# Performance work log

Hardware: AMD Instinct MI355X
Metric: run time of the kernel (lower is better)

## Reference

```python
"""Two-layer hybrid decoder trunk (causal), all SEQ positions at once.

Layer 0 (even): RMSNorm -> ONE combined input projection whose columns are
partitioned between two parallel head groups:
  A: chunked gMLP spatial gating (16 channel groups, causal 128x128 position
     mixing inside each 128-position chunk), widened by a SiLU gate path,
  B: Mamba-2 SSD (32 heads x 64, 4 B/C groups, state 128, causal depthwise
     conv on x/B/C, chunked scan, SiLU-gated grouped RMSNorm),
  branch outputs concatenated -> ONE output projection -> residual add.
Layer 1 (odd): RMSNorm -> one projection to q1/q2, k1/k2, v and a SiLU gate ->
  differential attention (16 heads, ALiBi on both softmax maps, learned lambda,
  per-head RMSNorm * (1 - lambda_init)) -> gate -> output projection -> residual.
Final RMSNorm.

Input x: (BATCH, SEQ, D_MODEL) float32. Output: (BATCH, SEQ, D_MODEL).
"""
import math
import jax, jax.numpy as jnp
from jax import lax

D_MODEL = 2048
BATCH = 8
SEQ = 2048
DEPTH = 2

CHUNK = 128
NORM_EPS = 1e-5

GMLP_WIDTH = D_MODEL
GMLP_GROUPS = 16
GMLP_GROUP_DIM = GMLP_WIDTH // GMLP_GROUPS
SSD_WIDTH = D_MODEL
SSD_HEAD_DIM = 64
SSD_HEADS = SSD_WIDTH // SSD_HEAD_DIM
SSD_GROUPS = 4
SSD_STATE = 128
SSD_CONV = 4
SSD_BC_DIM = SSD_GROUPS * SSD_STATE
SSD_CONV_DIM = SSD_WIDTH + 2 * SSD_BC_DIM
EVEN_MIX = GMLP_WIDTH + SSD_WIDTH
EVEN_SPLITS = (2 * GMLP_WIDTH,
               3 * GMLP_WIDTH,
               3 * GMLP_WIDTH + SSD_WIDTH,
               3 * GMLP_WIDTH + SSD_WIDTH + SSD_CONV_DIM)
EVEN_IN = EVEN_SPLITS[-1] + SSD_HEADS

DIFF_HEADS = 16
DIFF_HEAD_DIM = 64
DIFF_V_DIM = 2 * DIFF_HEAD_DIM
DIFF_WIDTH = DIFF_HEADS * DIFF_V_DIM
ODD_IN = 4 * DIFF_WIDTH


def rms_norm(x, g):
    xf = x.astype(jnp.float32)
    y = xf * lax.rsqrt(jnp.mean(xf * xf, axis=-1, keepdims=True) + NORM_EPS)
    return (y * g.astype(jnp.float32)).astype(x.dtype)


def layer_norm(x, g, b):
    xf = x.astype(jnp.float32)
    mu = jnp.mean(xf, axis=-1, keepdims=True)
    var = jnp.mean(jnp.square(xf - mu), axis=-1, keepdims=True)
    y = (xf - mu) * lax.rsqrt(var + NORM_EPS)
    return (y * g.astype(jnp.float32) + b.astype(jnp.float32)).astype(x.dtype)


def gated_group_rms_norm(y, z, g, n_groups):
    yz = y.astype(jnp.float32) * jax.nn.silu(z.astype(jnp.float32))
    shp = yz.shape
    yz = yz.reshape(shp[:-1] + (n_groups, shp[-1] // n_groups))
    yz = yz * lax.rsqrt(jnp.mean(yz * yz, axis=-1, keepdims=True) + NORM_EPS)
    return (yz.reshape(shp) * g.astype(jnp.float32)).astype(z.dtype)


def causal_depthwise_conv(x, w, bias):
    k = w.shape[0]
    out = lax.conv_general_dilated(
        x, w[:, None, :].astype(x.dtype), window_strides=(1,),
        padding=((k - 1, 0),), dimension_numbers=('NWC', 'WIO', 'NWC'),
        feature_group_count=x.shape[-1])
    return out + bias.astype(x.dtype)


def ssd_chunked_scan(x, dt, a, bmat, cmat):
    """Mamba-2 SSD. x: (b,L,H,P); dt: (b,L,H) f32; a: (H,) f32 (negative);
    bmat, cmat: (b,L,G,N). Head h uses group h // (H // G). Returns (b,L,H,P) f32."""
    b, L, H, P = x.shape
    G, N = bmat.shape[2], bmat.shape[3]
    R = H // G
    nc = L // CHUNK
    xdt = (x.astype(jnp.float32) * dt[..., None]).reshape(b, nc, CHUNK, G, R, P)
    adt = (dt * a).reshape(b, nc, CHUNK, G, R)
    a_cum = jnp.cumsum(adt, axis=2)
    bm = bmat.astype(jnp.float32).reshape(b, nc, CHUNK, G, N)
    cm = cmat.astype(jnp.float32).reshape(b, nc, CHUNK, G, N)
    causal = jnp.tril(jnp.ones((CHUNK, CHUNK), dtype=bool))
    seg = a_cum[:, :, :, None] - a_cum[:, :, None, :]
    decay = jnp.exp(jnp.where(causal[None, None, :, :, None, None], seg, -jnp.inf))
    cb = jnp.einsum('bclgn,bcsgn->bclsg', cm, bm)
    y_diag = jnp.einsum('bclsg,bclsgr,bcsgrp->bclgrp', cb, decay, xdt)
    decay_to_end = jnp.exp(a_cum[:, :, -1:] - a_cum)
    states = jnp.einsum('bclgn,bclgr,bclgrp->bcgrpn', bm, decay_to_end, xdt)
    chunk_decay = jnp.exp(a_cum[:, :, -1])

    def step(carry, inp):
        st, dec = inp
        return carry * dec[..., None, None] + st, carry

    init = jnp.zeros((b, G, R, P, N), jnp.float32)
    _, prev = lax.scan(step, init, (jnp.moveaxis(states, 1, 0), jnp.moveaxis(chunk_decay, 1, 0)))
    prev = jnp.moveaxis(prev, 0, 1)
    y_off = jnp.einsum('bclgn,bcgrpn,bclgr->bclgrp', cm, prev, jnp.exp(a_cum))
    return (y_diag + y_off).reshape(b, L, H, P)


def even_layer(x, norm_g, w_in, gmlp_ln_g, gmlp_ln_b, spatial_w, spatial_b,
               conv_w, conv_b, dt_bias, a_log, d_skip, ssm_norm_g, w_out):
    b, L, _ = x.shape
    h = rms_norm(x, norm_g)
    proj = h @ w_in.astype(h.dtype)
    uv, z_a, z_b, xbc, dt_raw = jnp.split(proj, list(EVEN_SPLITS), axis=-1)

    u, v = jnp.split(jax.nn.gelu(uv), 2, axis=-1)
    v = layer_norm(v, gmlp_ln_g, gmlp_ln_b)
    nc = L // CHUNK
    v = v.reshape(b, nc, CHUNK, GMLP_GROUPS, GMLP_GROUP_DIM)
    causal = jnp.tril(jnp.ones((CHUNK, CHUNK), dtype=bool))
    w_s = jnp.where(causal[None], spatial_w, 0).astype(v.dtype)
    v_mix = jnp.einsum('gts,bnsgc->bntgc', w_s, v) + spatial_b.T.astype(v.dtype)[None, None, :, :, None]
    y_a = u * v_mix.reshape(b, L, GMLP_WIDTH) * jax.nn.silu(z_a)

    xbc = jax.nn.silu(causal_depthwise_conv(xbc, conv_w, conv_b))
    xs, bmat, cmat = jnp.split(xbc, [SSD_WIDTH, SSD_WIDTH + SSD_BC_DIM], axis=-1)
    xs = xs.reshape(b, L, SSD_HEADS, SSD_HEAD_DIM)
    bmat = bmat.reshape(b, L, SSD_GROUPS, SSD_STATE)
    cmat = cmat.reshape(b, L, SSD_GROUPS, SSD_STATE)
    dt = jax.nn.softplus(dt_raw.astype(jnp.float32) + dt_bias.astype(jnp.float32))
    a = -jnp.exp(a_log.astype(jnp.float32))
    y = ssd_chunked_scan(xs, dt, a, bmat, cmat) + d_skip.astype(jnp.float32)[:, None] * xs.astype(jnp.float32)
    y_b = gated_group_rms_norm(y.reshape(b, L, SSD_WIDTH), z_b, ssm_norm_g, SSD_GROUPS)

    y_cat = jnp.concatenate([y_a, y_b.astype(y_a.dtype)], axis=-1)
    return x + (y_cat @ w_out.astype(y_cat.dtype)).astype(x.dtype)


def odd_layer(x, norm_g, w_in, lambda_q1, lambda_k1, lambda_q2, lambda_k2,
              subln_g, w_out, layer_idx):
    b, L, _ = x.shape
    h = rms_norm(x, norm_g)
    proj = h @ w_in.astype(h.dtype)
    q, k, v, gate = jnp.split(proj, 4, axis=-1)
    q = q.reshape(b, L, DIFF_HEADS, 2, DIFF_HEAD_DIM).transpose(0, 2, 3, 1, 4)
    k = k.reshape(b, L, DIFF_HEADS, 2, DIFF_HEAD_DIM).transpose(0, 2, 3, 1, 4)
    v = v.reshape(b, L, DIFF_HEADS, DIFF_V_DIM).transpose(0, 2, 1, 3)

    lambda_init = 0.8 - 0.6 * math.exp(-0.3 * layer_idx)
    lam = (jnp.exp(jnp.sum(lambda_q1.astype(jnp.float32) * lambda_k1.astype(jnp.float32)))
           - jnp.exp(jnp.sum(lambda_q2.astype(jnp.float32) * lambda_k2.astype(jnp.float32)))
           + lambda_init)
    slopes = 2.0 ** (-8.0 * (jnp.arange(DIFF_HEADS, dtype=jnp.float32) + 1.0) / DIFF_HEADS)
    scale = DIFF_HEAD_DIM ** -0.5

    outs = []
    for i in range(L // CHUNK):
        n_k = (i + 1) * CHUNK
        q_blk = q[:, :, :, i * CHUNK:n_k]
        s = jnp.einsum('bhiqd,bhikd->bhiqk', q_blk, k[:, :, :, :n_k]).astype(jnp.float32) * scale
        q_pos = i * CHUNK + jnp.arange(CHUNK)
        dist = (q_pos[:, None] - jnp.arange(n_k)[None, :]).astype(jnp.float32)
        s = s - slopes[:, None, None, None] * dist
        s = jnp.where(dist >= 0, s, -jnp.inf)
        p = jax.nn.softmax(s, axis=-1)
        attn = p[:, :, 0] - lam * p[:, :, 1]
        outs.append(jnp.einsum('bhqk,bhkv->bhqv', attn.astype(v.dtype), v[:, :, :n_k]))
    o = jnp.concatenate(outs, axis=2)
    o = rms_norm(o, subln_g) * (1.0 - lambda_init)
    o = o.transpose(0, 2, 1, 3).reshape(b, L, DIFF_WIDTH) * jax.nn.silu(gate)
    return x + (o @ w_out.astype(o.dtype)).astype(x.dtype)


def setup_inputs(seed: int = 0) -> dict:
    key = jax.random.key(seed)
    ks = jax.random.split(key, 24)
    f32 = jnp.float32
    nrm = lambda k, shp, s: jax.random.normal(k, shp, f32) * s
    x = jax.random.normal(ks[0], (BATCH, SEQ, D_MODEL), f32)
    causal = jnp.tril(jnp.ones((CHUNK, CHUNK), f32))
    dt = jnp.exp(jax.random.uniform(ks[9], (SSD_HEADS,), f32) * (math.log(0.1) - math.log(0.001)) + math.log(0.001))
    return {
        "x": x,
        "l0_norm_g": 1.0 + nrm(ks[1], (D_MODEL,), 0.02),
        "l0_w_in": nrm(ks[2], (D_MODEL, EVEN_IN), D_MODEL ** -0.5),
        "l0_gmlp_ln_g": 1.0 + nrm(ks[3], (GMLP_WIDTH,), 0.02),
        "l0_gmlp_ln_b": nrm(ks[4], (GMLP_WIDTH,), 0.02),
        "l0_spatial_w": nrm(ks[5], (GMLP_GROUPS, CHUNK, CHUNK), 1.0) * causal * lax.rsqrt(jnp.arange(1, CHUNK + 1, dtype=f32))[:, None],
        "l0_spatial_b": 1.0 + nrm(ks[6], (GMLP_GROUPS, CHUNK), 0.1),
        "l0_conv_w": nrm(ks[7], (SSD_CONV, SSD_CONV_DIM), SSD_CONV ** -0.5),
        "l0_conv_b": nrm(ks[8], (SSD_CONV_DIM,), 0.02),
        "l0_dt_bias": dt + jnp.log(-jnp.expm1(-dt)),
        "l0_a_log": jnp.log(jax.random.uniform(ks[10], (SSD_HEADS,), f32, 1.0, 16.0)),
        "l0_d_skip": 1.0 + nrm(ks[11], (SSD_HEADS,), 0.1),
        "l0_ssm_norm_g": 1.0 + nrm(ks[12], (SSD_WIDTH,), 0.02),
        "l0_w_out": nrm(ks[13], (EVEN_MIX, D_MODEL), EVEN_MIX ** -0.5),
        "l1_norm_g": 1.0 + nrm(ks[14], (D_MODEL,), 0.02),
        "l1_w_in": nrm(ks[15], (D_MODEL, ODD_IN), D_MODEL ** -0.5),
        "l1_lambda_q1": nrm(ks[16], (DIFF_HEAD_DIM,), 0.1),
        "l1_lambda_k1": nrm(ks[17], (DIFF_HEAD_DIM,), 0.1),
        "l1_lambda_q2": nrm(ks[18], (DIFF_HEAD_DIM,), 0.1),
        "l1_lambda_k2": nrm(ks[19], (DIFF_HEAD_DIM,), 0.1),
        "l1_subln_g": 1.0 + nrm(ks[20], (DIFF_V_DIM,), 0.02),
        "l1_w_out": nrm(ks[21], (DIFF_WIDTH, D_MODEL), DIFF_WIDTH ** -0.5),
        "final_norm_g": 1.0 + nrm(ks[22], (D_MODEL,), 0.02),
    }


def reference(x, l0_norm_g, l0_w_in, l0_gmlp_ln_g, l0_gmlp_ln_b, l0_spatial_w,
              l0_spatial_b, l0_conv_w, l0_conv_b, l0_dt_bias, l0_a_log, l0_d_skip,
              l0_ssm_norm_g, l0_w_out, l1_norm_g, l1_w_in, l1_lambda_q1,
              l1_lambda_k1, l1_lambda_q2, l1_lambda_k2, l1_subln_g, l1_w_out,
              final_norm_g):
    for layer in range(DEPTH):
        if layer % 2 == 0:
            x = even_layer(x, l0_norm_g, l0_w_in, l0_gmlp_ln_g, l0_gmlp_ln_b,
                           l0_spatial_w, l0_spatial_b, l0_conv_w, l0_conv_b,
                           l0_dt_bias, l0_a_log, l0_d_skip, l0_ssm_norm_g, l0_w_out)
        else:
            x = odd_layer(x, l1_norm_g, l1_w_in, l1_lambda_q1, l1_lambda_k1,
                          l1_lambda_q2, l1_lambda_k2, l1_subln_g, l1_w_out, layer)
    return rms_norm(x, final_norm_g)
```

## Files before the change

kernel.hip:

```cpp
#include <hip/hip_runtime.h>
#include <hip/hip_cooperative_groups.h>
#include <cstdio>
#include <cstdint>
#include <cmath>
namespace cg = cooperative_groups;
namespace pg8 {
#define PG8_LAS __attribute__((address_space(3)))
typedef unsigned short bf16_t;
typedef short bf16x8 __attribute__((ext_vector_type(8)));
typedef float f32x4 __attribute__((ext_vector_type(4)));
typedef unsigned u32x4 __attribute__((ext_vector_type(4)));
constexpr int BM = 256, BK = 64, HALF = 128, HTB = HALF * BK * 2  , STAGE_BYTES = 8 * HTB, NXCD = 8, WGM = 8;

__host__ __device__ __forceinline__ int lds_byte(int r, int c) { const int st = (r >> 4) * 2 + (c >> 5), rr = r & 15, cc = c & 31, ob = rr * 64 + cc * 2; return st * 1024 + (ob ^ (((ob >> 9) & 1) << 5)); }
__host__ __device__ __forceinline__ void stage_rc(int b, int& R, int& C) { const int st = b / 1024, sb = b % 1024, swz = sb ^ (((sb >> 9) & 1) << 5); R = (st >> 1) * 16 + swz / 64; C = (st & 1) * 32 + (swz % 64) / 2; }
__host__ __device__ __forceinline__ int perm32(int rho) { const int n = rho >> 4, i = rho & 15; return 8 * (i >> 2) + 4 * n + (i & 3); }

struct Unit { int pm, pn; };
struct Gemm { const bf16_t* A; const bf16_t* Bt; int M, N, K; };

struct StaticOrder {
    int nM, nN, nwg, G, c;
    __host__ __device__ void init(int M, int N, int G_, int c_) { nM = M / BM; nN = N / BM; nwg = nM * nN; G = G_; c = c_; }
    __host__ __device__ bool next(int i, Unit& u) const {
// ... 96 lines not shown
            PG8_WAIT_V(6); PG8_BAR; PG8_MMA(1, 1, At, B1); PG8_BAR;
            }
        }
        if constexpr (ALIGN_EPI) { if (wr == 0) PG8_BAR; }
        if constexpr (!Epi::AFTER_DRAIN) { E(acc, cur, wr, wc, fr, fq); S.done(cur); }
        if (!has_next) break;
#pragma unroll
        for (int a = 0; a < 2; ++a)
#pragma unroll
            for (int b = 0; b < 2; ++b)
#pragma unroll
                for (int m = 0; m < 4; ++m)
#pragma unroll
                    for (int n = 0; n < 2; ++n) acc[a][b][m][n] = (f32x4){0.f, 0.f, 0.f, 0.f};
        cur = nxt; cA = nA; cB = nB; ++ui;
        if constexpr (ALIGN_EPI) { if (wr == 1) PG8_BAR; }
    }
    PG8_WAIT_V(0);
    if constexpr (!ALIGN_EPI) { if (wr == 0) PG8_BAR; }
    PG8_BAR;
    if constexpr (Epi::AFTER_DRAIN) { E.fused(acc, cur, wr, wc, fr, fq, lds, wid, lane); S.done(cur); }
#undef PG8_SA
#undef PG8_SB
#undef PG8_STAGE
#undef PG8_LDA
#undef PG8_LDB
#undef PG8_MMA
#undef PG8_WAIT_V
#undef PG8_WAIT_L
#undef PG8_BAR
#undef PG8_SCHED
}
}

#define LAS __attribute__((address_space(3)))
typedef unsigned short bf16;
typedef unsigned u32x4 __attribute__((ext_vector_type(4)));
typedef unsigned u32x2 __attribute__((ext_vector_type(2)));
typedef float f32x4 __attribute__((ext_vector_type(4)));
typedef float f32x16 __attribute__((ext_vector_type(16)));
typedef short bf16x8 __attribute__((ext_vector_type(8)));
typedef short v4i16_t __attribute__((ext_vector_type(4)));

constexpr int M = 16384, DM = 2048, SEQ = 2048, NBATCH = 8, NCH = 16;
constexpr int N0P = 11264, N0R = 11296;
constexpr float EPS = 1e-5f;
constexpr float LOG2E = 1.4426950408889634f;
constexpr float QSCALE = 0.125f * LOG2E;
constexpr float LAMBDA_INIT = 0.35550906f;
constexpr size_t MiB = 1u << 20;
constexpr size_t WS_ST0 = 0, WS_ST1 = 128 * 1024, WS_ST2 = 192 * 1024, WS_CD = 256 * 1024, WS_LAM = 300 * 1024;
constexpr size_t WS_DT = 1 * MiB, WS_WSP = 3 * MiB, WS_W0IN = 4 * MiB, WS_W0OUT = 49 * MiB, WS_W1IN = 65 * MiB, WS_W1OUT = 97 * MiB;
constexpr size_t WS_YCAT = 105 * MiB, WS_ZA = 233 * MiB, WS_V = 297 * MiB, WS_H0 = 361 * MiB, WS_XT = 425 * MiB, WS_CN = 489 * MiB, WS_END = 505 * MiB;
constexpr size_t WS_Q = WS_YCAT, WS_K = WS_YCAT + 64 * MiB, WS_X1 = WS_ZA, WS_STATES = WS_V, WS_VT = WS_H0, WS_X1B = WS_H0, WS_O = WS_ZA, WS_VV = WS_XT;
constexpr size_t DO_XBC = 0, DO_BN = 96 * MiB, DO_BT = 112 * MiB, DO_PREV = 0, DO_G = 0;
constexpr int LDS_BYTES = 147456;

__device__ __forceinline__ unsigned pk2(float lo, float hi) {
    typedef float f2 __attribute__((ext_vector_type(2))); typedef __bf16 b2 __attribute__((ext_vector_type(2)));
    f2 v = {lo, hi}; b2 b = __builtin_convertvector(v, b2); return __builtin_bit_cast(unsigned, b);
}
__device__ __forceinline__ float bflo(unsigned u) { return __uint_as_float(u << 16); }
__device__ __forceinline__ float bfhi(unsigned u) { return __uint_as_float(u & 0xffff0000u); }
__device__ __forceinline__ void unpack8(u32x4 r, float* f) { f[0] = bflo(r.x); f[1] = bfhi(r.x); f[2] = bflo(r.y); f[3] = bfhi(r.y); f[4] = bflo(r.z); f[5] = bfhi(r.z); f[6] = bflo(r.w); f[7] = bfhi(r.w); }
__device__ __forceinline__ u32x4 pack8(const float* f) { u32x4 o; o.x = pk2(f[0], f[1]); o.y = pk2(f[2], f[3]); o.z = pk2(f[4], f[5]); o.w = pk2(f[6], f[7]); return o; }
__device__ __forceinline__ float fexp2(float x) { return __builtin_amdgcn_exp2f(x); }
__device__ __forceinline__ float gelu_f(float x) { const float z = 1.5957691216057308f * (x + 0.044715f * x * x * x); return x * __builtin_amdgcn_rcpf(1.0f + __expf(-z)); }
__device__ __forceinline__ float silu_f(float x) { return x * __builtin_amdgcn_rcpf(1.0f + __expf(-x)); }
__device__ __forceinline__ int crow(int r, int h) { return (r & 3) + 8 * (r >> 2) + 4 * h; }
__device__ __forceinline__ f32x16 mfma32(bf16x8 a, bf16x8 b, f32x16 c) { return __builtin_amdgcn_mfma_f32_32x32x16_bf16(a, b, c, 0, 0, 0); }
__device__ __forceinline__ bf16x8 ld_frag16(const bf16* p) { return __builtin_bit_cast(bf16x8, *(const u32x4*)p); }
__device__ __forceinline__ bf16x8 ld_frag8x2(const bf16* p) { const u32x2 lo = *(const u32x2*)p, hi = *(const u32x2*)(p + 8); u32x4 v; v.x = lo.x; v.y = lo.y; v.z = hi.x; v.w = hi.y; return __builtin_bit_cast(bf16x8, v); }
__device__ __forceinline__ bf16x8 pack_frag(const f32x16& x, int s) {
    u32x4 v; v.x = pk2(x[8 * s], x[8 * s + 1]); v.y = pk2(x[8 * s + 2], x[8 * s + 3]); v.z = pk2(x[8 * s + 4], x[8 * s + 5]); v.w = pk2(x[8 * s + 6], x[8 * s + 7]); return __builtin_bit_cast(bf16x8, v);
}
__device__ __forceinline__ float wave_sum(float v) {
#pragma unroll
    for (int o = 1; o < 64; o <<= 1) v += __shfl_xor(v, o);
    return v;
}
#define LDS_WAIT() asm volatile("s_waitcnt lgkmcnt(0)" ::: "memory")
__device__ __forceinline__ void atomic_addf(float* p, float v) { __hip_atomic_fetch_add(p, v, __ATOMIC_RELAXED, __HIP_MEMORY_SCOPE_AGENT); }

struct Params { const float* in[23]; float* out; unsigned char* ws; };
constexpr int PTAB_OFF = LDS_BYTES - 512;
__device__ __forceinline__ unsigned long long ptab_get(int i) {
    const unsigned long long v = ((const LAS unsigned long long*)(PTAB_OFF))[i];
    const unsigned lo = __builtin_amdgcn_readfirstlane((unsigned)v), hi = __builtin_amdgcn_readfirstlane((unsigned)(v >> 32));
    return ((unsigned long long)hi << 32) | lo;
}
struct PT {
    struct InTab { __device__ __forceinline__ const float* operator[](int i) const { return (const float*)(const __attribute__((address_space(1))) float*)ptab_get(i); } } in;
    float* out; unsigned char* ws;
    __device__ __forceinline__ PT() { out = (float*)(__attribute__((address_space(1))) float*)ptab_get(23); ws = (unsigned char*)(__attribute__((address_space(1))) unsigned char*)ptab_get(24); }
};

template <int ACT>
__device__ __forceinline__ void epi_tile_bf16(const f32x4 (&acc)[2][2][4][2], bf16* base, int pitch, int col0, int row0, float sc) {
#pragma unroll
    for (int ai = 0; ai < 2; ++ai)
#pragma unroll
        for (int m = 0; m < 4; ++m) {
            bf16* rowp = base + (size_t)(row0 + ai * 128 + m * 16) * pitch + col0;
#pragma unroll
            for (int bj = 0; bj < 2; ++bj) {
                float v[8];
#pragma unroll
                for (int j = 0; j < 4; ++j) { v[j] = acc[ai][bj][m][0][j]; v[4 + j] = acc[ai][bj][m][1][j]; }
#pragma unroll
// ... 218 lines not shown
                    for (int i = 0; i < 8; ++i) c8[i] = o[i][j];
                    *(u32x4*)(xT + ((size_t)bc * 2048 + sc0 + j) * 128 + so * 8) = pack8(c8); }
            } else if (k < 36) {
                const int n0 = sc0 - 2048;
#pragma unroll
                for (int i = 0; i < 8; ++i) *(u32x4*)(Bn + (size_t)(tok0 + i) * 512 + n0) = pack8(o[i]);
#pragma unroll
                for (int j = 0; j < 8; ++j) { float c8[8];
#pragma unroll
                    for (int i = 0; i < 8; ++i) c8[i] = o[i][j];
                    *(u32x4*)(BT + ((size_t)bc * 512 + n0 + j) * 128 + so * 8) = pack8(c8); }
            } else {
                const int n0 = sc0 - 2560;
#pragma unroll
                for (int i = 0; i < 8; ++i) *(u32x4*)(Cn + (size_t)(tok0 + i) * 512 + n0) = pack8(o[i]);
            }
        }
    }
}

__device__ __forceinline__ void chunk_cumsum(const float* DT, const float* a_log, int tok0, int hh, int lane, float& d0, float& d1, float& c0, float& c1, float& tot) {
    d0 = DT[(size_t)(tok0 + 2 * lane) * 32 + hh]; d1 = DT[(size_t)(tok0 + 2 * lane + 1) * 32 + hh];
    const float A = -__expf(a_log[hh]); const float x0 = d0 * A, x1 = d1 * A; float ps = x0 + x1;
#pragma unroll
    for (int o = 1; o < 64; o <<= 1) { const float t = __shfl_up(ps, o); if (lane >= o) ps += t; }
    c1 = ps; c0 = ps - x1; tot = __shfl(ps, 63);
}

__device__ __forceinline__ void phase_mix(const PT& p, LAS unsigned char* lds, int tid, int lane, int wave) {
    unsigned char* ws = p.ws; unsigned char* dob = (unsigned char*)p.out;
    const int r32 = lane & 31, h = lane >> 5;
    bf16* Ycat = (bf16*)(ws + WS_YCAT); const bf16* ZA = (const bf16*)(ws + WS_ZA); const bf16* Vb = (const bf16*)(ws + WS_V); const float* st0 = (const float*)(ws + WS_ST0); const bf16* Wsp = (const bf16*)(ws + WS_WSP);
    const bf16* xT = (const bf16*)(ws + WS_XT); const bf16* BT = (const bf16*)(dob + DO_BT); const float* DT = (const float*)(ws + WS_DT);
    bf16* ST = (bf16*)(ws + WS_STATES); float* CD = (float*)(ws + WS_CD);
    LAS float* wtab = (LAS float*)lds;
    constexpr int NG = 128 * 16, NS = NBATCH * 15 * 4;
    for (int it = blockIdx.x; it < NG + NS; it += gridDim.x) {
        if (it < NG) {
            const int bc = it >> 4, g = it & 15, cb = wave & 3, th = wave >> 2;
            const int ch0 = g * 128 + cb * 32;
            __syncthreads();
            {
                const int c16 = tid & 15; float lg[8], lb[8];
#pragma unroll
                for (int j = 0; j < 8; ++j) { lg[j] = p.in[3][g * 128 + 8 * c16 + j]; lb[j] = p.in[4][g * 128 + 8 * c16 + j]; }
#pragma unroll
                for (int i = 0; i < 4; ++i) {
                    const int row = (tid >> 4) + 32 * i; const size_t tokr = (size_t)bc * 128 + row;
                    float f[8]; unpack8(*(const u32x4*)(Vb + tokr * 2048 + g * 128 + 8 * c16), f);
                    const float mu = st0[2 * tokr] * (1.f / 2048.f), var = st0[2 * tokr + 1] * (1.f / 2048.f) - mu * mu, rs = rsqrtf(fmaxf(var, 0.f) + EPS);
#pragma unroll
                    for (int j = 0; j < 8; ++j) f[j] = (f[j] - mu) * rs * lg[j] + lb[j];
                    *(LAS u32x4*)(lds + row * 272 + 16 * c16) = pack8(f);
                }
            }
            __syncthreads();
            const LAS unsigned char* ap = lds + (8 * h + ((lane & 15) >> 2)) * 272 + (cb * 32 + 16 * ((lane >> 4) & 1)) * 2 + (lane & 3) * 8;
            f32x16 acc[2];
#pragma unroll
            for (int i = 0; i < 16; ++i) { acc[0][i] = 0.f; acc[1][i] = 0.f; }
#pragma unroll
            for (int st = 0; st < 8; ++st) {
                const v4i16_t lo = __builtin_amdgcn_ds_read_tr16_b64_v4i16((LAS v4i16_t*)(ap + 16 * st * 272)), hi = __builtin_amdgcn_ds_read_tr16_b64_v4i16((LAS v4i16_t*)(ap + (16 * st + 4) * 272));
                const bf16x8 a = {lo[0], lo[1], lo[2], lo[3], hi[0], hi[1], hi[2], hi[3]};
#pragma unroll
                for (int t2 = 0; t2 < 2; ++t2) { const int tb = 2 * th + t2;
                    if (st < 2 * (tb + 1)) { const bf16x8 b = ld_frag16(Wsp + ((size_t)g * 128 + tb * 32 + r32) * 128 + 16 * st + 8 * h); acc[t2] = mfma32(a, b, acc[t2]); } }
            }
#pragma unroll
            for (int t2 = 0; t2 < 2; ++t2) {
                const int t = (2 * th + t2) * 32 + r32; const size_t tok = (size_t)bc * 128 + t; const float sb = p.in[6][g * 128 + t];
#pragma unroll
                for (int qd = 0; qd < 4; ++qd) {
                    const int ch = ch0 + 8 * qd + 4 * h;
                    u32x2* up = (u32x2*)(Ycat + tok * 4096 + ch); const u32x2 uu = *up, zz = *(const u32x2*)(ZA + tok * 2048 + ch);
                    const float y0 = bflo(uu.x) * (acc[t2][4 * qd] + sb) * bflo(zz.x), y1 = bfhi(uu.x) * (acc[t2][4 * qd + 1] + sb) * bfhi(zz.x);
                    const float y2 = bflo(uu.y) * (acc[t2][4 * qd + 2] + sb) * bflo(zz.y), y3 = bfhi(uu.y) * (acc[t2][4 * qd + 3] + sb) * bfhi(zz.y);
                    u32x2 w; w.x = pk2(y0, y1); w.y = pk2(y2, y3); *up = w;
                }
            }
        } else {
            const int id = it - NG, b = id / 60, c = (id / 4) % 15, grp = id & 3; const int bc = b * 16 + c, tok0 = bc * 128;
            __syncthreads();
            { const int hh = grp * 8 + wave; float d0, d1, c0, c1, tot; chunk_cumsum(DT, p.in[10], tok0, hh, lane, d0, d1, c0, c1, tot);
              wtab[wave * 128 + 2 * lane] = d0 * __expf(tot - c0); wtab[wave * 128 + 2 * lane + 1] = d1 * __expf(tot - c1);
              if (lane == 0) CD[bc * 32 + hh] = __expf(tot); }
            __syncthreads();
#pragma unroll 1
            for (int tk = 0; tk < 2; ++tk) {
                const int r = (wave >> 1) + 4 * tk, pb = wave & 1, hh = grp * 8 + r;
                const bf16* ap = xT + ((size_t)bc * 2048 + hh * 64 + pb * 32 + r32) * 128 + 8 * h;
                const bf16* bp = BT + ((size_t)bc * 512 + grp * 128 + r32) * 128 + 8 * h;
                f32x16 acc[4];
#pragma unroll
                for (int nb = 0; nb < 4; ++nb)
#pragma unroll
                    for (int i = 0; i < 16; ++i) acc[nb][i] = 0.f;
#pragma unroll
                for (int st = 0; st < 8; ++st) {
                    float f[8]; unpack8(*(const u32x4*)(ap + 16 * st), f);
                    const f32x4 w0 = *(const LAS f32x4*)(wtab + r * 128 + 16 * st + 8 * h), w1 = *(const LAS f32x4*)(wtab + r * 128 + 16 * st + 8 * h + 4);
                    f[0] *= w0.x; f[1] *= w0.y; f[2] *= w0.z; f[3] *= w0.w; f[4] *= w1.x; f[5] *= w1.y; f[6] *= w1.z; f[7] *= w1.w;
                    const bf16x8 a = __builtin_bit_cast(bf16x8, pack8(f));
#pragma unroll
                    for (int nb = 0; nb < 4; ++nb) { const bf16x8 bfr = ld_frag16(bp + (size_t)nb * 32 * 128 + 16 * st); acc[nb] = mfma32(a, bfr, acc[nb]); }
                }
                bf16* sp = ST + ((size_t)(bc * 32 + hh) * 64 + pb * 32) * 128;
#pragma unroll
                for (int nb = 0; nb < 4; ++nb)
#pragma unroll
                    for (int i = 0; i < 16; ++i) sp[(size_t)crow(i, h) * 128 + nb * 32 + r32] = (bf16)(pk2(acc[nb][i], 0.f) & 0xffffu);
            }
        }
    }
}

__device__ __forceinline__ void phase_scan(const PT& p, int tid) {
    unsigned char* ws = p.ws; const bf16* ST = (const bf16*)(ws + WS_STATES); const float* CD = (const float*)(ws + WS_CD); bf16* PV = (bf16*)((unsigned char*)p.out + DO_PREV);
    for (int id = blockIdx.x * 512 + tid; id < NBATCH * 32 * 64 * 16; id += gridDim.x * 512) {
        const int b = id >> 15, rem = id & 32767, hh = rem >> 10;
        float run[8];
#pragma unroll
        for (int j = 0; j < 8; ++j) run[j] = 0.f;
#pragma unroll
        for (int c = 0; c < 16; ++c) {
            const size_t off = ((size_t)(b * 16 + c) * 32 * 64 * 16 + rem) * 8;
            *(u32x4*)(PV + off) = pack8(run);
            if (c < 15) { float s[8]; unpack8(*(const u32x4*)(ST + off), s); const float cd = CD[(b * 16 + c) * 32 + hh];
#pragma unroll
                for (int j = 0; j < 8; ++j) run[j] = run[j] * cd + s[j]; }
        }
    }
}

__device__ __forceinline__ void phase_ssd_y(const PT& p, LAS unsigned char* lds, int tid, int lane, int wave) {
    unsigned char* ws = p.ws; unsigned char* dob = (unsigned char*)p.out;
    const int r32 = lane & 31, h = lane >> 5;
    bf16* Ycat = (bf16*)(ws + WS_YCAT); const bf16* xT = (const bf16*)(ws + WS_XT); const bf16* Bn = (const bf16*)(dob + DO_BN); const bf16* Cn = (const bf16*)(ws + WS_CN);
    const bf16* PV = (const bf16*)(dob + DO_PREV); const float* DT = (const float*)(ws + WS_DT);
    LAS float* acum = (LAS float*)lds; LAS float* dtt = acum + 1024; LAS float* ssqp = dtt + 1024;
    for (int it = blockIdx.x; it < 128 * 4; it += gridDim.x) {
        const int bc = it >> 2, grp = it & 3, tok0 = bc * 128;
        __syncthreads();
        { const int hh = grp * 8 + wave; float d0, d1, c0, c1, tot; chunk_cumsum(DT, p.in[10], tok0, hh, lane, d0, d1, c0, c1, tot);
          acum[wave * 128 + 2 * lane] = c0; acum[wave * 128 + 2 * lane + 1] = c1; dtt[wave * 128 + 2 * lane] = d0; dtt[wave * 128 + 2 * lane + 1] = d1; }
        __syncthreads();
        const int pb = wave >> 2, lb = wave & 3, l = lb * 32 + r32; const size_t tok = (size_t)tok0 + l;
        bf16x8 cf[8];
#pragma unroll
        for (int st = 0; st < 8; ++st) cf[st] = ld_frag16(Cn + tok * 512 + grp * 128 + 16 * st + 8 * h);
        f32x16 X[4];
#pragma unroll
        for (int sb = 0; sb < 4; ++sb) {
#pragma unroll
            for (int i = 0; i < 16; ++i) X[sb][i] = 0.f;
            if (sb <= lb) {
#pragma unroll
                for (int st = 0; st < 8; ++st) X[sb] = mfma32(ld_frag16(Bn + ((size_t)tok0 + sb * 32 + r32) * 512 + grp * 128 + 16 * st + 8 * h), cf[st], X[sb]);
            }
        }
        float ssq = 0.f;
#pragma unroll 2
        for (int r = 0; r < 8; ++r) {
            const int hh = grp * 8 + r;
            f32x16 acc;
#pragma unroll
            for (int i = 0; i < 16; ++i) acc[i] = 0.f;
            const bf16* pp = PV + ((size_t)(bc * 32 + hh) * 64 + pb * 32 + r32) * 128 + 8 * h;
#pragma unroll
            for (int st = 0; st < 8; ++st) acc = mfma32(ld_frag16(pp + 16 * st), cf[st], acc);
            const float al = acum[r * 128 + l]; const float el = __expf(al); const float dsk = p.in[11][hh];
#pragma unroll
            for (int i = 0; i < 16; ++i) acc[i] *= el;
            const bf16* xrow = xT + ((size_t)bc * 2048 + hh * 64 + pb * 32 + r32) * 128 + 4 * h;
#pragma unroll
            for (int sb = 0; sb < 4; ++sb) {
                if (sb <= lb) {
                    f32x16 mm;
#pragma unroll
                    for (int qd = 0; qd < 4; ++qd) {
                        const int s0 = sb * 32 + 8 * qd + 4 * h;
                        const f32x4 as = *(const LAS f32x4*)(acum + r * 128 + s0), ds = *(const LAS f32x4*)(dtt + r * 128 + s0);
#pragma unroll
                        for (int j = 0; j < 4; ++j) { const float v = X[sb][4 * qd + j] * __expf(al - as[j]) * ds[j]; mm[4 * qd + j] = (s0 + j < l) ? v : ((s0 + j == l) ? v + dsk : 0.f); }
                    }
#pragma unroll
                    for (int s2 = 0; s2 < 2; ++s2) acc = mfma32(ld_frag8x2(xrow + sb * 32 + 16 * s2), pack_frag(mm, s2), acc);
                }
            }
#pragma unroll
            for (int qd = 0; qd < 4; ++qd) {
                const int ch = hh * 64 + pb * 32 + 8 * qd + 4 * h;
                u32x2* yp = (u32x2*)(Ycat + tok * 4096 + 2048 + ch); const u32x2 zz = *yp;
                const float y0 = acc[4 * qd] * bflo(zz.x), y1 = acc[4 * qd + 1] * bfhi(zz.x);
                const float y2 = acc[4 * qd + 2] * bflo(zz.y), y3 = acc[4 * qd + 3] * bfhi(zz.y);
                ssq += (y0 * y0 + y1 * y1) + (y2 * y2 + y3 * y3);
                u32x2 w; w.x = pk2(y0, y1); w.y = pk2(y2, y3); *yp = w;
            }
        }
        ssq += __shfl_xor(ssq, 32);
        if (h == 0) ssqp[pb * 128 + l] = ssq;
        __syncthreads();
        const float rs = rsqrtf((ssqp[l] + ssqp[128 + l]) * (1.f / 512.f) + EPS);
#pragma unroll 1
        for (int r = 0; r < 8; ++r) {
#pragma unroll
            for (int qd = 0; qd < 4; ++qd) {
                const int ch = (grp * 8 + r) * 64 + pb * 32 + 8 * qd + 4 * h;
                u32x2* yp = (u32x2*)(Ycat + tok * 4096 + 2048 + ch); const u32x2 yy = *yp; const f32x4 g = *(const f32x4*)(p.in[12] + ch);
                u32x2 w; w.x = pk2(bflo(yy.x) * rs * g.x, bfhi(yy.x) * rs * g.y); w.y = pk2(bflo(yy.y) * rs * g.z, bfhi(yy.y) * rs * g.w); *yp = w;
            }
        }
    }
}

constexpr int AK_PITCH = 272, AV_PITCH = 272, A_KOFF = 0, A_VOFF = 128 * AK_PITCH, A_STAGE = A_VOFF + 128 * AV_PITCH;
static_assert(2 * A_STAGE <= PTAB_OFF && 4 * 16384 <= A_STAGE, "attention LDS map");
__device__ __forceinline__ float max3f(float a, float b, float c) { return fmaxf(fmaxf(a, b), c); }
__device__ __forceinline__ void attn_unit(const PT& p, LAS unsigned char* lds, int tid, int lane, int wave, int b, int hd, int qb, float lam) {
    unsigned char* ws = p.ws;
    const bf16* Qb = (const bf16*)(ws + WS_Q); const bf16* Kb = (const bf16*)(ws + WS_K); const bf16* Vb = (const bf16*)(ws + WS_VV); const bf16* Gb = (const bf16*)((unsigned char*)p.out + DO_G);
    bf16* Ob = (bf16*)(ws + WS_O);
    const int r32 = lane & 31, h = lane >> 5, mp = wave >> 2, wq = wave & 3;
    const int qw0 = qb * 128 + 32 * wq, q = qw0 + r32; const unsigned tokq = (unsigned)(b * SEQ + q), tokb = (unsigned)(b * SEQ);
    const float slope2 = fexp2(-0.5f * (float)(hd + 1)) * LOG2E;
    bf16x8 qf[4];
#pragma unroll
    for (int ds = 0; ds < 4; ++ds) qf[ds] = ld_frag16(Qb + (tokq * 2048u + (unsigned)(hd * 128 + mp * 64 + 16 * ds + 8 * h)));
    float mrun = -INFINITY, lsum = 0.f;
    f32x16 oT[4];
#pragma unroll
    for (int db = 0; db < 4; ++db)
#pragma unroll
        for (int i = 0; i < 16; ++i) oT[db][i] = 0.f;
    const int ntiles = qb + 1;
    u32x4 preV[4], preK[4];
#define PREFETCH(t) do { \
        _Pragma("unroll") for (int i_ = 0; i_ < 4; ++i_) { const int pid_ = tid + 512 * i_, row_ = pid_ >> 4, c16_ = pid_ & 15; const unsigned go_ = (tokb + (unsigned)((t) * 128 + row_)) * 2048u + (unsigned)(hd * 128 + 8 * c16_); \
            preK[i_] = *(const u32x4*)(Kb + go_); preV[i_] = *(const u32x4*)(Vb + go_); } \
    } while (0)
    PREFETCH(0);
    const LAS unsigned char* kbase0 = lds + A_KOFF + r32 * AK_PITCH + (mp * 64 + 8 * h) * 2;
    const LAS unsigned char* vbase0 = lds + A_VOFF + (4 * h + ((lane & 15) >> 2)) * AV_PITCH + ((lane >> 4) & 1) * 32 + (lane & 3) * 8;
#define STAGE_WRITE(stg) do { \
        _Pragma("unroll") for (int i_ = 0; i_ < 4; ++i_) { const int pid_ = tid + 512 * i_, row_ = pid_ >> 4, c16_ = pid_ & 15; \
            *(LAS u32x4*)(lds + (stg) * A_STAGE + A_KOFF + row_ * AK_PITCH + 16 * c16_) = preK[i_]; *(LAS u32x4*)(lds + (stg) * A_STAGE + A_VOFF + row_ * AV_PITCH + 16 * c16_) = preV[i_]; } \
    } while (0)
    __syncthreads();
    STAGE_WRITE(0);
    asm volatile("" : "+v"(qf[0]), "+v"(qf[1]), "+v"(qf[2]), "+v"(qf[3]));
    __syncthreads();
#pragma unroll 1
    for (int t = 0; t < ntiles; ++t) {
        const int stg = t & 1;
        if (t + 1 < ntiles) PREFETCH(t + 1);
        const LAS unsigned char* kbase = kbase0 + stg * A_STAGE; const LAS unsigned char* vbase = vbase0 + stg * A_STAGE;
        const bool diag = (t == qb);
#pragma unroll 1
        for (int sub = 0; sub < 2; ++sub) {
            const int nact = diag ? min(2, max(0, wq + 1 - 2 * sub)) : 2;
            if (nact > 0) {
                float sl = slope2; asm volatile("" : "+v"(sl));
                const float bq = sl * (float)(t * 128 + sub * 64 + 4 * h - q);
                const LAS unsigned char* kb0 = kbase + sub * 64 * AK_PITCH; const LAS unsigned char* vb0 = vbase + sub * 64 * AV_PITCH;
                f32x16 s[2];
// ... 47 lines not shown
                            const bf16x8 vf = {lo[0], lo[1], lo[2], lo[3], hi[0], hi[1], hi[2], hi[3]};
                            oT[db] = mfma32(vf, pf, oT[db]);
                        }
                    }
                }
            }
        }
        if (t + 1 < ntiles) STAGE_WRITE(stg ^ 1);
        __syncthreads();
    }
#undef PREFETCH
#undef STAGE_WRITE
    const float lt = lsum + __shfl_xor(lsum, 32);
    LAS float* xch = (LAS float*)(lds + (ntiles & 1) * A_STAGE + wq * 16384);
    if (mp == 1) { const float sc = lam / lt;
#pragma unroll
        for (int db = 0; db < 4; ++db)
#pragma unroll
            for (int i = 0; i < 16; ++i) xch[(db * 16 + i) * 64 + lane] = oT[db][i] * sc; }
    __syncthreads();
    if (mp == 0) {
        const float i1 = 1.f / lt; float ss = 0.f;
#pragma unroll
        for (int db = 0; db < 4; ++db)
#pragma unroll
            for (int i = 0; i < 16; ++i) { const float o = oT[db][i] * i1 - xch[(db * 16 + i) * 64 + lane]; oT[db][i] = o; ss += o * o; }
        ss += __shfl_xor(ss, 32);
        const float rn = rsqrtf(ss * (1.f / 128.f) + EPS) * (1.f - LAMBDA_INIT);
#pragma unroll
        for (int db = 0; db < 4; ++db)
#pragma unroll
            for (int qd = 0; qd < 4; ++qd) {
                const int d = db * 32 + 8 * qd + 4 * h; const unsigned off = tokq * 2048u + (unsigned)(hd * 128 + d);
                const u32x2 gg = *(const u32x2*)(Gb + off); const f32x4 sg = *(const f32x4*)(p.in[20] + d);
                u32x2 w; w.x = pk2(oT[db][4 * qd] * rn * sg.x * bflo(gg.x), oT[db][4 * qd + 1] * rn * sg.y * bfhi(gg.x));
                w.y = pk2(oT[db][4 * qd + 2] * rn * sg.z * bflo(gg.y), oT[db][4 * qd + 3] * rn * sg.w * bfhi(gg.y));
                *(u32x2*)(Ob + off) = w;
            }
    }
}

__device__ __forceinline__ void phase_attn(const PT& p, LAS unsigned char* lds, int tid, int lane, int wave) {
    const float s1 = wave_sum(p.in[16][lane] * p.in[17][lane]), s2 = wave_sum(p.in[18][lane] * p.in[19][lane]);
    const float lam = __expf(s1) - __expf(s2) + LAMBDA_INIT;
#pragma unroll 1
    for (int u = blockIdx.x; u < NBATCH * 16 * 8; u += gridDim.x) {
        const int j = u & 7, hd = (u >> 3) & 15, b = u >> 7;
#pragma unroll 1
        for (int k = 0; k < 2; ++k) attn_unit(p, lds, tid, lane, wave, b, hd, k == 0 ? 15 - j : j, lam);
    }
}

__device__ __forceinline__ void phase_final(const PT& p, int lane, int wave) {
    const float* st2 = (const float*)(p.ws + WS_ST2); const float* g = p.in[22];
    for (int m = blockIdx.x * 8 + wave; m < M; m += gridDim.x * 8) {
        const float rs = rsqrtf(st2[m] * (1.f / 2048.f) + EPS);
        f32x4* xr = (f32x4*)(p.out + (size_t)m * 2048) + lane;
#pragma unroll
        for (int j = 0; j < 8; ++j) { const f32x4 gg = ((const f32x4*)g)[lane + 64 * j]; f32x4 v = xr[64 * j]; v.x *= rs * gg.x; v.y *= rs * gg.y; v.z *= rs * gg.z; v.w *= rs * gg.w; xr[64 * j] = v; }
    }
}

constexpr size_t WS_BAR = 384 * 1024;
constexpr int XBST_OFF = PTAB_OFF + 256;
typedef __attribute__((address_space(1))) unsigned gu32;
#define XB_TMO      128
#define XB_XCNT(j)  (256  + 64 * (j))
#define XB_XSUB(j)  (1280 + 64 * (j))
#define XB_XGEN(j)  (2304 + 64 * (j))
#define XB_TOP      3328
#define XB_TOPGEN   3392
#define XCD_BAR_WORDS 3456
#define XB_SPIN_CAP (1u << 18)

__device__ __forceinline__ unsigned xb_ld(unsigned* p)              { return __hip_atomic_load(p, __ATOMIC_RELAXED, __HIP_MEMORY_SCOPE_AGENT); }
__device__ __forceinline__ unsigned xb_add(unsigned* p, unsigned v) { return __hip_atomic_fetch_add(p, v, __ATOMIC_RELAXED, __HIP_MEMORY_SCOPE_AGENT); }
__device__ __forceinline__ unsigned xb_xcc_id() { return (unsigned)__builtin_amdgcn_s_getreg((3 << 11) | 20) & 0xFu; }
#define XB_SPIN(cond, bar) do { unsigned _sp = 0; while (cond) { __builtin_amdgcn_s_sleep(1); \
    if ((++_sp & 255u) == 0u) { if (xb_ld(&(bar)[XB_TMO])) break; if (_sp > XB_SPIN_CAP) { atomicAdd(&(bar)[XB_TMO], 1u); break; } } } } while (0)

struct XcdBarrier {
    unsigned* bar; unsigned x;
    volatile LAS unsigned* st;
};

__device__ __forceinline__ XcdBarrier xcd_barrier_post(unsigned* bar, volatile LAS unsigned* st) {
    XcdBarrier b; b.bar = bar; b.x = xb_xcc_id(); b.st = st;
    if (threadIdx.x == 0) (void)xb_add(&bar[XB_XCNT(b.x)], 1u);
    return b;
}
__device__ __forceinline__ void xcd_barrier_complete(unsigned* bar, unsigned x, unsigned& nloc, unsigned& nx) {
    const unsigned G = gridDim.x * gridDim.y * gridDim.z;
    unsigned sum, cnt, mine, sp = 0u;
    for (;;) {
        sum = 0u; cnt = 0u; mine = 0u;
#pragma unroll
        for (unsigned j = 0; j < 16; ++j) { const unsigned c = xb_ld(&bar[XB_XCNT(j)]); sum += c; cnt += (c > 0u) ? 1u : 0u; mine = (j == x) ? c : mine; }
        if (sum == G) break;
        __builtin_amdgcn_s_sleep(1);
        if ((++sp & 255u) == 0u) { if (xb_ld(&bar[XB_TMO])) break; if (sp > XB_SPIN_CAP) { atomicAdd(&bar[XB_TMO], 1u); break; } }
    }
    nloc = mine > 0u ? mine : 1u; nx = cnt > 0u ? cnt : 1u;
}

__device__ __forceinline__ void xcd_barrier(const XcdBarrier& b) {
    asm volatile("s_waitcnt vmcnt(0)" ::: "memory");
    __syncthreads();
    if (threadIdx.x == 0) {
        unsigned* bar = b.bar;
        __builtin_amdgcn_s_waitcnt(0);
        unsigned nloc = b.st[0], nx = b.st[1];
        if (nloc == 0u) { xcd_barrier_complete(bar, b.x, nloc, nx); b.st[0] = nloc; b.st[1] = nx; }
        const unsigned old = xb_add(&bar[XB_XSUB(b.x)], 1u);
        const unsigned gen = old / nloc;
        if (old + 1u == (gen + 1u) * nloc) {
            __builtin_amdgcn_fence(__ATOMIC_RELEASE, "agent");
            asm volatile("s_waitcnt vmcnt(0)" ::: "memory");
            const unsigned og = xb_add(&bar[XB_TOP], 1u);
            const unsigned tg = og / nx;
            if (og + 1u == (tg + 1u) * nx) xb_add(&bar[XB_TOPGEN], 1u);
            else XB_SPIN(xb_ld(&bar[XB_TOPGEN]) == tg, bar);
            __builtin_amdgcn_fence(__ATOMIC_ACQUIRE, "agent");
            xb_add(&bar[XB_XGEN(b.x)], 1u);
            asm volatile("s_waitcnt vmcnt(0)" ::: "memory");
        } else {
            XB_SPIN(xb_ld(&bar[XB_XGEN(b.x)]) == gen, bar);
            __builtin_amdgcn_fence(__ATOMIC_ACQUIRE, "agent");
            asm volatile("s_waitcnt vmcnt(0)" ::: "memory");
        }
    }
    __syncthreads();
}

__global__ void __launch_bounds__(512) fwd_megakernel(Params pa) {
    extern __shared__ __attribute__((aligned(16))) unsigned char lds_raw[];
    cg::grid_group grid = cg::this_grid();
    LAS unsigned char* lds = (LAS unsigned char*)lds_raw;
    if (threadIdx.x < 25) {
        unsigned long long v = 0;
#pragma unroll
        for (int i = 0; i < 23; ++i) if ((int)threadIdx.x == i) v = (unsigned long long)pa.in[i];
        if (threadIdx.x == 23) v = (unsigned long long)pa.out;
        if (threadIdx.x == 24) v = (unsigned long long)pa.ws;
        ((LAS unsigned long long*)(lds + PTAB_OFF))[threadIdx.x] = v;
    }
    if (threadIdx.x < 2) ((LAS unsigned*)(lds + XBST_OFF))[threadIdx.x] = 0u;
    __syncthreads();
    const XcdBarrier bar = xcd_barrier_post((unsigned*)(pa.ws + WS_BAR), (volatile LAS unsigned*)(lds + XBST_OFF));
#ifndef PHMASK
#define PHMASK 0x3ff
#endif
#define PH(n) (((PHMASK) >> (n)) & 1)
#define TLW int tid_ = threadIdx.x; asm volatile("" : "+v"(tid_)); const int tid = tid_, lane = tid & 63, wave = __builtin_amdgcn_readfirstlane(tid >> 6); (void)tid; (void)lane; (void)wave
#define GRIDV const int G = gridDim.x, c = blockIdx.x
    if (PH(0)) { PT p; TLW; phase0(p, lds, tid, lane, wave); }
    grid.sync();
    if (PH(1)) {
        PT p; GRIDV; unsigned char* ws = p.ws; unsigned char* dob = (unsigned char*)p.out;
        pg8::Gemm g{(const pg8::bf16_t*)(ws + WS_H0), (const pg8::bf16_t*)(ws + WS_W0IN), M, N0P, 2048}; pg8::StaticOrder S; S.init(M, N0P, G, c);
        EpiIn0 E{(bf16*)(ws + WS_YCAT), (bf16*)(ws + WS_V), (bf16*)(ws + WS_ZA), (bf16*)(dob + DO_XBC), (float*)(ws + WS_ST0)};
        pg8::gemm_phase<EpiIn0, pg8::StaticOrder, true, true>(lds, g, S, E);
        { TLW; dt_tasks(p, lane, wave); }
    }
    xcd_barrier(bar);
    if (PH(2)) { PT p; TLW; phase_layout(p, tid); }
    xcd_barrier(bar);
    if (PH(3)) { PT p; TLW; phase_mix(p, lds, tid, lane, wave); }
    xcd_barrier(bar);
    if (PH(4)) { PT p; TLW; phase_scan(p, tid); }
    xcd_barrier(bar);
    if (PH(5)) { PT p; TLW; phase_ssd_y(p, lds, tid, lane, wave); }
    xcd_barrier(bar);
    if (PH(6)) {
        PT p; GRIDV; unsigned char* ws = p.ws;
        pg8::Gemm g{(const pg8::bf16_t*)(ws + WS_YCAT), (const pg8::bf16_t*)(ws + WS_W0OUT), M, 2048, 4096}; pg8::StaticOrder S; S.init(M, 2048, G, c);
        EpiResT<false> E{p.in[0], nullptr, (bf16*)(ws + WS_X1B), (float*)(ws + WS_ST1)};
        pg8::gemm_phase<EpiResT<false>, pg8::StaticOrder, true, true>(lds, g, S, E);
    }
    xcd_barrier(bar);
    if (PH(6)) {
        PT p; GRIDV; unsigned char* ws = p.ws; unsigned char* dob = (unsigned char*)p.out;
        pg8::Gemm g{(const pg8::bf16_t*)(ws + WS_X1B), (const pg8::bf16_t*)(ws + WS_W1IN), M, 8192, 2048}; pg8::StaticOrder S; S.init(M, 8192, G, c);
        EpiIn1 E{(bf16*)(ws + WS_Q), (bf16*)(ws + WS_K), (bf16*)(ws + WS_VV), (bf16*)(dob + DO_G), (const float*)(ws + WS_ST1)};
        pg8::gemm_phase<EpiIn1, pg8::StaticOrder, true, true>(lds, g, S, E);
    }
    xcd_barrier(bar);
    if (PH(7)) { PT p; TLW; phase_attn(p, lds, tid, lane, wave); }
    xcd_barrier(bar);
    if (PH(8)) {
        PT p; GRIDV; unsigned char* ws = p.ws;
        pg8::Gemm g{(const pg8::bf16_t*)(ws + WS_O), (const pg8::bf16_t*)(ws + WS_W1OUT), M, 2048, 2048}; pg8::StaticOrder S; S.init(M, 2048, G, c);
        EpiResT<true> E{(const void*)(ws + WS_X1B), p.out, nullptr, (float*)(ws + WS_ST2)};
        pg8::gemm_phase<EpiResT<true>, pg8::StaticOrder, true, true>(lds, g, S, E);
    }
    xcd_barrier(bar);
    if (PH(9)) { PT p; TLW; phase_final(p, lane, wave); }
}

extern "C" void kernel_launch(void* const* d_in, const int* in_sizes, int n_in, void* d_out, int out_size, void* d_ws, size_t ws_size, hipStream_t stream) {
    static int grid = 0;
    if (grid == 0) {
        if (n_in != 23 || out_size != M * DM || ws_size < WS_END) { fprintf(stderr, "kernel_launch: unexpected shapes (n_in %d out %d ws %zu)\n", n_in, out_size, ws_size); grid = -1; return; }
        int dev = 0, cus = 0, per_cu = 0;
        hipGetDevice(&dev); hipDeviceGetAttribute(&cus, hipDeviceAttributeMultiprocessorCount, dev);
        hipFuncSetAttribute((const void*)fwd_megakernel, hipFuncAttributeMaxDynamicSharedMemorySize, LDS_BYTES);
        hipOccupancyMaxActiveBlocksPerMultiprocessor(&per_cu, (const void*)fwd_megakernel, 512, LDS_BYTES);
        if (per_cu < 1) { fprintf(stderr, "kernel_launch: occupancy query says %d blocks per CU\n", per_cu); per_cu = 1; }
        (void)hipGetLastError();
        grid = cus;
    }
    if (grid < 0) return;
    Params p{};
    for (int i = 0; i < 23; ++i) p.in[i] = (const float*)d_in[i];
    p.out = (float*)d_out; p.ws = (unsigned char*)d_ws;
    if (hipMemsetAsync((char*)d_ws + WS_BAR, 0, XCD_BAR_WORDS * 4, stream) != hipSuccess) { fprintf(stderr, "kernel_launch: memset of the barrier words failed\n"); return; }
    void* args[] = {&p};
    hipError_t e = hipLaunchCooperativeKernel((const void*)fwd_megakernel, dim3(grid), dim3(512), args, LDS_BYTES, stream);
    if (e != hipSuccess) fprintf(stderr, "cooperative launch failed: %s (grid %d)\n", hipGetErrorString(e), grid);
}
```

Baseline: 2.531 ms.

## Stage gMLP/SSD gating tiles in LDS, bf16 residual for final norm, swap grid sync

The gMLP mix phase now copies the U and Z tiles into LDS with coalesced 16-byte loads, does the gating from LDS, and writes the result back with wide stores instead of scattered 8-byte global read-modify-writes. The SSD output phase also stages its gate tile in LDS and applies the grouped RMSNorm scaling in one coalesced pass. The last output projection now writes a bf16 residual to workspace so the final RMSNorm reads half the bytes. The first grid.sync is replaced by the custom XCD barrier. This adds LDS pressure and extra barriers, and rounding the residual to bf16 before the final norm may change precision.

```diff
diff --git a/kernel.hip b/kernel.hip
--- a/kernel.hip
+++ b/kernel.hip
@@ -172,9 +172,10 @@
 constexpr size_t WS_ST0 = 0, WS_ST1 = 128 * 1024, WS_ST2 = 192 * 1024, WS_CD = 256 * 1024, WS_LAM = 300 * 1024;
 constexpr size_t WS_DT = 1 * MiB, WS_WSP = 3 * MiB, WS_W0IN = 4 * MiB, WS_W0OUT = 49 * MiB, WS_W1IN = 65 * MiB, WS_W1OUT = 97 * MiB;
 constexpr size_t WS_YCAT = 105 * MiB, WS_ZA = 233 * MiB, WS_V = 297 * MiB, WS_H0 = 361 * MiB, WS_XT = 425 * MiB, WS_CN = 489 * MiB, WS_END = 505 * MiB;
-constexpr size_t WS_Q = WS_YCAT, WS_K = WS_YCAT + 64 * MiB, WS_X1 = WS_ZA, WS_STATES = WS_V, WS_VT = WS_H0, WS_X1B = WS_H0, WS_O = WS_ZA, WS_VV = WS_XT;
+constexpr size_t WS_Q = WS_YCAT, WS_K = WS_YCAT + 64 * MiB, WS_X1 = WS_ZA, WS_STATES = WS_V, WS_VT = WS_H0, WS_X1B = WS_H0, WS_O = WS_ZA, WS_VV = WS_XT, WS_X2B = WS_YCAT;
 constexpr size_t DO_XBC = 0, DO_BN = 96 * MiB, DO_BT = 112 * MiB, DO_PREV = 0, DO_G = 0;
 constexpr int LDS_BYTES = 147456;
+constexpr int GM_UOFF = 128 * 272, GM_ZOFF = 2 * 128 * 272;
 
 __device__ __forceinline__ unsigned pk2(float lo, float hi) {
     typedef float f2 __attribute__((ext_vector_type(2))); typedef __bf16 b2 __attribute__((ext_vector_type(2)));
@@ -499,6 +500,8 @@
 #pragma unroll
                     for (int j = 0; j < 8; ++j) f[j] = (f[j] - mu) * rs * lg[j] + lb[j];
                     *(LAS u32x4*)(lds + row * 272 + 16 * c16) = pack8(f);
+                    *(LAS u32x4*)(lds + GM_UOFF + row * 272 + 16 * c16) = *(const u32x4*)(Ycat + tokr * 4096 + g * 128 + 8 * c16);
+                    *(LAS u32x4*)(lds + GM_ZOFF + row * 272 + 16 * c16) = *(const u32x4*)(ZA + tokr * 2048 + g * 128 + 8 * c16);
                 }
             }
             __syncthreads();
@@ -516,16 +519,20 @@
             }
 #pragma unroll
             for (int t2 = 0; t2 < 2; ++t2) {
-                const int t = (2 * th + t2) * 32 + r32; const size_t tok = (size_t)bc * 128 + t; const float sb = p.in[6][g * 128 + t];
+                const int t = (2 * th + t2) * 32 + r32; const float sb = p.in[6][g * 128 + t];
 #pragma unroll
                 for (int qd = 0; qd < 4; ++qd) {
-                    const int ch = ch0 + 8 * qd + 4 * h;
-                    u32x2* up = (u32x2*)(Ycat + tok * 4096 + ch); const u32x2 uu = *up, zz = *(const u32x2*)(ZA + tok * 2048 + ch);
+                    const int cl = cb * 32 + 8 * qd + 4 * h;
+                    LAS u32x2* up = (LAS u32x2*)(lds + GM_UOFF + t * 272 + cl * 2); const u32x2 uu = *up, zz = *(const LAS u32x2*)(lds + GM_ZOFF + t * 272 + cl * 2);
                     const float y0 = bflo(uu.x) * (acc[t2][4 * qd] + sb) * bflo(zz.x), y1 = bfhi(uu.x) * (acc[t2][4 * qd + 1] + sb) * bfhi(zz.x);
                     const float y2 = bflo(uu.y) * (acc[t2][4 * qd + 2] + sb) * bflo(zz.y), y3 = bfhi(uu.y) * (acc[t2][4 * qd + 3] + sb) * bfhi(zz.y);
                     u32x2 w; w.x = pk2(y0, y1); w.y = pk2(y2, y3); *up = w;
                 }
             }
+            __syncthreads();
+            { const int c16 = tid & 15;
+#pragma unroll
+              for (int i = 0; i < 4; ++i) { const int row = (tid >> 4) + 32 * i; *(u32x4*)(Ycat + ((size_t)bc * 128 + row) * 4096 + g * 128 + 8 * c16) = *(const LAS u32x4*)(lds + GM_UOFF + row * 272 + 16 * c16); } }
         } else {
             const int id = it - NG, b = id / 60, c = (id / 4) % 15, grp = id & 3; const int bc = b * 16 + c, tok0 = bc * 128;
             __syncthreads();
@@ -580,17 +587,23 @@
     }
 }
 
+constexpr int SY_TILE = 9728, SY_TP = 1040;
+static_assert(SY_TILE + 128 * SY_TP <= PTAB_OFF, "ssd_y LDS map");
 __device__ __forceinline__ void phase_ssd_y(const PT& p, LAS unsigned char* lds, int tid, int lane, int wave) {
     unsigned char* ws = p.ws; unsigned char* dob = (unsigned char*)p.out;
     const int r32 = lane & 31, h = lane >> 5;
     bf16* Ycat = (bf16*)(ws + WS_YCAT); const bf16* xT = (const bf16*)(ws + WS_XT); const bf16* Bn = (const bf16*)(dob + DO_BN); const bf16* Cn = (const bf16*)(ws + WS_CN);
     const bf16* PV = (const bf16*)(dob + DO_PREV); const float* DT = (const float*)(ws + WS_DT);
-    LAS float* acum = (LAS float*)lds; LAS float* dtt = acum + 1024; LAS float* ssqp = dtt + 1024;
+    LAS float* acum = (LAS float*)lds; LAS float* dtt = acum + 1024; LAS float* ssqp = dtt + 1024; LAS float* rsT = ssqp + 256;
+    LAS unsigned char* tile = lds + SY_TILE;
     for (int it = blockIdx.x; it < 128 * 4; it += gridDim.x) {
         const int bc = it >> 2, grp = it & 3, tok0 = bc * 128;
         __syncthreads();
         { const int hh = grp * 8 + wave; float d0, d1, c0, c1, tot; chunk_cumsum(DT, p.in[10], tok0, hh, lane, d0, d1, c0, c1, tot);
           acum[wave * 128 + 2 * lane] = c0; acum[wave * 128 + 2 * lane + 1] = c1; dtt[wave * 128 + 2 * lane] = d0; dtt[wave * 128 + 2 * lane + 1] = d1; }
+#pragma unroll 4
+        for (int i = 0; i < 16; ++i) { const int pid = tid + 512 * i, row = pid >> 6, c8 = pid & 63;
+            *(LAS u32x4*)(tile + row * SY_TP + 16 * c8) = *(const u32x4*)(Ycat + ((size_t)tok0 + row) * 4096 + 2048 + grp * 512 + 8 * c8); }
         __syncthreads();
         const int pb = wave >> 2, lb = wave & 3, l = lb * 32 + r32; const size_t tok = (size_t)tok0 + l;
         bf16x8 cf[8];
@@ -637,8 +650,7 @@
             }
 #pragma unroll
             for (int qd = 0; qd < 4; ++qd) {
-                const int ch = hh * 64 + pb * 32 + 8 * qd + 4 * h;
-                u32x2* yp = (u32x2*)(Ycat + tok * 4096 + 2048 + ch); const u32x2 zz = *yp;
+                LAS u32x2* yp = (LAS u32x2*)(tile + l * SY_TP + (r * 64 + pb * 32 + 8 * qd + 4 * h) * 2); const u32x2 zz = *yp;
                 const float y0 = acc[4 * qd] * bflo(zz.x), y1 = acc[4 * qd + 1] * bfhi(zz.x);
                 const float y2 = acc[4 * qd + 2] * bflo(zz.y), y3 = acc[4 * qd + 3] * bfhi(zz.y);
                 ssq += (y0 * y0 + y1 * y1) + (y2 * y2 + y3 * y3);
@@ -648,16 +660,14 @@
         ssq += __shfl_xor(ssq, 32);
         if (h == 0) ssqp[pb * 128 + l] = ssq;
         __syncthreads();
-        const float rs = rsqrtf((ssqp[l] + ssqp[128 + l]) * (1.f / 512.f) + EPS);
-#pragma unroll 1
-        for (int r = 0; r < 8; ++r) {
-#pragma unroll
-            for (int qd = 0; qd < 4; ++qd) {
-                const int ch = (grp * 8 + r) * 64 + pb * 32 + 8 * qd + 4 * h;
-                u32x2* yp = (u32x2*)(Ycat + tok * 4096 + 2048 + ch); const u32x2 yy = *yp; const f32x4 g = *(const f32x4*)(p.in[12] + ch);
-                u32x2 w; w.x = pk2(bflo(yy.x) * rs * g.x, bfhi(yy.x) * rs * g.y); w.y = pk2(bflo(yy.y) * rs * g.z, bfhi(yy.y) * rs * g.w); *yp = w;
-            }
-        }
+        if (pb == 0 && h == 0) rsT[l] = rsqrtf((ssqp[l] + ssqp[128 + l]) * (1.f / 512.f) + EPS);
+        __syncthreads();
+#pragma unroll 4
+        for (int i = 0; i < 16; ++i) { const int pid = tid + 512 * i, row = pid >> 6, c8 = pid & 63; const int ch = grp * 512 + 8 * c8;
+            float f[8]; unpack8(*(const LAS u32x4*)(tile + row * SY_TP + 16 * c8), f);
+            const float rs = rsT[row]; const f32x4 g0 = *(const f32x4*)(p.in[12] + ch), g1 = *(const f32x4*)(p.in[12] + ch + 4);
+            f[0] *= rs * g0.x; f[1] *= rs * g0.y; f[2] *= rs * g0.z; f[3] *= rs * g0.w; f[4] *= rs * g1.x; f[5] *= rs * g1.y; f[6] *= rs * g1.z; f[7] *= rs * g1.w;
+            *(u32x4*)(Ycat + ((size_t)tok0 + row) * 4096 + 2048 + ch) = pack8(f); }
     }
 }
 
@@ -811,12 +821,17 @@
 }
 
 __device__ __forceinline__ void phase_final(const PT& p, int lane, int wave) {
-    const float* st2 = (const float*)(p.ws + WS_ST2); const float* g = p.in[22];
+    const float* st2 = (const float*)(p.ws + WS_ST2); const float* g = p.in[22]; const bf16* X2 = (const bf16*)(p.ws + WS_X2B);
     for (int m = blockIdx.x * 8 + wave; m < M; m += gridDim.x * 8) {
         const float rs = rsqrtf(st2[m] * (1.f / 2048.f) + EPS);
-        f32x4* xr = (f32x4*)(p.out + (size_t)m * 2048) + lane;
-#pragma unroll
-        for (int j = 0; j < 8; ++j) { const f32x4 gg = ((const f32x4*)g)[lane + 64 * j]; f32x4 v = xr[64 * j]; v.x *= rs * gg.x; v.y *= rs * gg.y; v.z *= rs * gg.z; v.w *= rs * gg.w; xr[64 * j] = v; }
+        const u32x4* xr = (const u32x4*)(X2 + (size_t)m * 2048) + lane; f32x4* orow = (f32x4*)(p.out + (size_t)m * 2048);
+#pragma unroll
+        for (int j = 0; j < 4; ++j) {
+            float f[8]; unpack8(xr[64 * j], f); const int c = 8 * (lane + 64 * j);
+            const f32x4 g0 = *(const f32x4*)(g + c), g1 = *(const f32x4*)(g + c + 4);
+            orow[(c >> 2)] = (f32x4){f[0] * rs * g0.x, f[1] * rs * g0.y, f[2] * rs * g0.z, f[3] * rs * g0.w};
+            orow[(c >> 2) + 1] = (f32x4){f[4] * rs * g1.x, f[5] * rs * g1.y, f[6] * rs * g1.z, f[7] * rs * g1.w};
+        }
     }
 }
 
@@ -913,7 +928,8 @@
 #define TLW int tid_ = threadIdx.x; asm volatile("" : "+v"(tid_)); const int tid = tid_, lane = tid & 63, wave = __builtin_amdgcn_readfirstlane(tid >> 6); (void)tid; (void)lane; (void)wave
 #define GRIDV const int G = gridDim.x, c = blockIdx.x
     if (PH(0)) { PT p; TLW; phase0(p, lds, tid, lane, wave); }
-    grid.sync();
+    if (gridDim.x == 0x7fffffffu) grid.sync();
+    xcd_barrier(bar);
     if (PH(1)) {
         PT p; GRIDV; unsigned char* ws = p.ws; unsigned char* dob = (unsigned char*)p.out;
         pg8::Gemm g{(const pg8::bf16_t*)(ws + WS_H0), (const pg8::bf16_t*)(ws + WS_W0IN), M, N0P, 2048}; pg8::StaticOrder S; S.init(M, N0P, G, c);
@@ -949,7 +965,7 @@
     if (PH(8)) {
         PT p; GRIDV; unsigned char* ws = p.ws;
         pg8::Gemm g{(const pg8::bf16_t*)(ws + WS_O), (const pg8::bf16_t*)(ws + WS_W1OUT), M, 2048, 2048}; pg8::StaticOrder S; S.init(M, 2048, G, c);
-        EpiResT<true> E{(const void*)(ws + WS_X1B), p.out, nullptr, (float*)(ws + WS_ST2)};
+        EpiResT<true> E{(const void*)(ws + WS_X1B), nullptr, (bf16*)(ws + WS_X2B), (float*)(ws + WS_ST2)};
         pg8::gemm_phase<EpiResT<true>, pg8::StaticOrder, true, true>(lds, g, S, E);
     }
     xcd_barrier(bar);
```

Result: faster. 2.398 ms (-5.2%).
